# Kernel tuning notes

Hardware: AMD Instinct MI355X
Metric: run time of the kernel (lower is better)

The kernel has to match this reference:

```python
"""Two layers of a hybrid diffusion / flow-matching backbone over latent tokens.

Each layer: adaLN-modulated RMSNorm -> one combined input projection whose columns feed
(A) a bidirectional RG-LRU branch (centred depthwise conv, forward + backward real-gated
linear recurrences with separate gate/decay parameters, GeLU gate branch) and
(B) a multi-scale PoolFormer branch (four channel groups, centred windows 2/4/8/16,
mean minus token, per-group linear map, per-channel scale), plus two per-channel sigmoid
branch gates. Each branch is projected to D_MODEL, gated, summed, then one output projection.
Then an adaLN-modulated squared-ReLU MLP. Context tokens pass through the same weights,
modulated by c_ctx, and see only context; latent recurrences start from the final context
state of their direction. One final RMSNorm on the latent stream.

Inputs: x (B, SEQ, D), c (B, D), ctx (B, CTX_LEN, D), c_ctx (D,), per-layer parameters
stacked on a leading DEPTH axis. Output: (B, SEQ, D).
"""
import jax, jax.numpy as jnp
from jax import lax

D_MODEL = 1024
BATCH = 4
SEQ = 4096
DEPTH = 2

GRID_W = 64
CTX_LEN = 256
D_LRU = 1024
LRU_HEADS = 16
LRU_HEAD_DIM = D_LRU // LRU_HEADS
CONV_WIDTH = 4
CONV_PAD = (2, 1)
LRU_C = 8.0
D_POOL = 512
POOL_WINDOWS = (2, 4, 8, 16)
POOL_GROUP = D_POOL // len(POOL_WINDOWS)
D_FF = 4 * D_MODEL
N_BRANCH = 2
D_IN = 2 * D_LRU + D_POOL + N_BRANCH * D_MODEL
IN_SPLITS = (D_LRU, 2 * D_LRU, 2 * D_LRU + D_POOL)
N_MOD = 6
EPS = 1e-6


def rms_norm(x, g):
    xf = x.astype(jnp.float32)
    y = xf * lax.rsqrt(jnp.mean(xf * xf, axis=-1, keepdims=True) + EPS)
    return (y * g.astype(jnp.float32)).astype(x.dtype)


def modulate(x, g, shift, scale):
    return rms_norm(x, g) * (1.0 + scale[:, None, :]) + shift[:, None, :]


def depthwise_conv(u, w, b):
    y = lax.conv_general_dilated(
        u, w[:, None, :].astype(u.dtype), window_strides=(1,), padding=[CONV_PAD],
        dimension_numbers=('NWC', 'WIO', 'NWC'), feature_group_count=u.shape[-1])
    return y + b


def rglru_coeffs(uc, w_r, b_r, w_i, b_i, lam):
    bsz, L, _ = uc.shape
    uh = uc.reshape(bsz, L, LRU_HEADS, LRU_HEAD_DIM)
    r = jax.nn.sigmoid(jnp.einsum('blhd,hde->blhe', uh, w_r).reshape(bsz, L, D_LRU) + b_r)
    i = jax.nn.sigmoid(jnp.einsum('blhd,hde->blhe', uh, w_i).reshape(bsz, L, D_LRU) + b_i)
    log_a = -LRU_C * r.astype(jnp.float32) * jax.nn.softplus(-lam.astype(jnp.float32))
    a = jnp.exp(log_a)
    b = jnp.sqrt(-jnp.expm1(2.0 * log_a)) * (i * uc).astype(jnp.float32)
    return a, b


def linear_scan(a, b, h0, reverse):
    if reverse:
        a, b = jnp.flip(a, axis=1), jnp.flip(b, axis=1)
    b = b.at[:, 0].add(a[:, 0] * h0)

    def combine(e1, e2):
        a1, b1 = e1
        a2, b2 = e2
        return a1 * a2, a2 * b1 + b2

    _, h = lax.associative_scan(combine, (a, b), axis=1)
    if reverse:
        h = jnp.flip(h, axis=1)
    return h


def rglru_bidirectional(u_lat, u_ctx, conv_w, conv_b, w_r, b_r, w_i, b_i, lam):
    uc_l = depthwise_conv(u_lat, conv_w, conv_b)
    uc_c = depthwise_conv(u_ctx, conv_w, conv_b)
    h0 = jnp.zeros((u_ctx.shape[0], D_LRU), jnp.float32)
    out_l = jnp.zeros(uc_l.shape, jnp.float32)
    out_c = jnp.zeros(uc_c.shape, jnp.float32)
    for d, rev in enumerate((False, True)):
        a_c, b_c = rglru_coeffs(uc_c, w_r[d], b_r[d], w_i[d], b_i[d], lam[d])
        h_c = linear_scan(a_c, b_c, h0, rev)
        h_final = h_c[:, 0] if rev else h_c[:, -1]
        a_l, b_l = rglru_coeffs(uc_l, w_r[d], b_r[d], w_i[d], b_i[d], lam[d])
        out_l = out_l + linear_scan(a_l, b_l, h_final, rev)
        out_c = out_c + h_c
    return out_l.astype(u_lat.dtype), out_c.astype(u_ctx.dtype)


def pool_mixer(p, pool_w, pool_scale):
    L = p.shape[-2]
    pf = p.astype(jnp.float32)
    cs = jnp.concatenate([jnp.zeros_like(pf[..., :1, :]), jnp.cumsum(pf, axis=-2)], axis=-2)
    t = jnp.arange(L)
    groups = []
    for gi, w in enumerate(POOL_WINDOWS):
        sl = slice(gi * POOL_GROUP, (gi + 1) * POOL_GROUP)
        lo = jnp.clip(t - w // 2, 0, L)
        hi = jnp.clip(t + w - w // 2, 0, L)
        csg = cs[..., sl]
        mean = (jnp.take(csg, hi, axis=-2) - jnp.take(csg, lo, axis=-2)) / (hi - lo).astype(jnp.float32)[:, None]
        groups.append(mean - pf[..., sl])
    m = jnp.stack(groups, axis=-2)
    y = jnp.einsum('bnlgc,gce->bnlge', m.astype(p.dtype), pool_w)
    return y.reshape(p.shape) * pool_scale


def branch_merge(h_lru, g, p_mixed, gt, w_lru_out, w_pool_out, w_o):
    lru_out = (h_lru * jax.nn.gelu(g)) @ w_lru_out
    pool_out = p_mixed @ w_pool_out
    g_lru, g_pool = jnp.split(jax.nn.sigmoid(gt), N_BRANCH, axis=-1)
    return (g_lru * lru_out + g_pool * pool_out) @ w_o


def sq_relu_mlp(h, w1, w2):
    return jnp.square(jax.nn.relu(h @ w1)) @ w2


def setup_inputs(seed: int = 0) -> dict:
    key = jax.random.key(seed)
    ks = jax.random.split(key, 24)
    f32 = jnp.float32
    D, L_ = D_MODEL, DEPTH

    def nrm(k, shape, scale):
        return jax.random.normal(k, shape, f32) * scale

    u = jax.random.uniform(ks[15], (L_, 2, D_LRU), f32, minval=0.9, maxval=0.999)
    return {
        "x": nrm(ks[0], (BATCH, SEQ, D), 1.0),
        "c": nrm(ks[1], (BATCH, D), 1.0),
        "ctx": nrm(ks[2], (BATCH, CTX_LEN, D), 1.0),
        "c_ctx": nrm(ks[3], (D,), 1.0),
        "w_ada": nrm(ks[4], (L_, D, N_MOD * D), 0.5 * D ** -0.5),
        "b_ada": nrm(ks[5], (L_, N_MOD * D), 0.02),
        "norm1_g": 1.0 + nrm(ks[6], (L_, D), 0.05),
        "norm2_g": 1.0 + nrm(ks[7], (L_, D), 0.05),
        "w_in": nrm(ks[8], (L_, D, D_IN), D ** -0.5),
        "conv_w": nrm(ks[9], (L_, CONV_WIDTH, D_LRU), CONV_WIDTH ** -0.5),
        "conv_b": nrm(ks[10], (L_, D_LRU), 0.02),
        "lru_w_r": nrm(ks[11], (L_, 2, LRU_HEADS, LRU_HEAD_DIM, LRU_HEAD_DIM), LRU_HEAD_DIM ** -0.5),
        "lru_b_r": nrm(ks[12], (L_, 2, D_LRU), 0.02),
        "lru_w_i": nrm(ks[13], (L_, 2, LRU_HEADS, LRU_HEAD_DIM, LRU_HEAD_DIM), LRU_HEAD_DIM ** -0.5),
        "lru_b_i": nrm(ks[14], (L_, 2, D_LRU), 0.02),
        "lru_lambda": jnp.log(u) - jnp.log1p(-u),
        "w_lru_out": nrm(ks[16], (L_, D_LRU, D), D_LRU ** -0.5),
        "pool_w": nrm(ks[17], (L_, len(POOL_WINDOWS), POOL_GROUP, POOL_GROUP), POOL_GROUP ** -0.5),
        "pool_scale": 1.0 + nrm(ks[18], (L_, D_POOL), 0.1),
        "w_pool_out": nrm(ks[19], (L_, D_POOL, D), D_POOL ** -0.5),
        "w_o": nrm(ks[20], (L_, D, D), D ** -0.5),
        "mlp_w1": nrm(ks[21], (L_, D, D_FF), D ** -0.5),
        "mlp_w2": nrm(ks[22], (L_, D_FF, D), D_FF ** -0.5),
        "final_g": 1.0 + nrm(ks[23], (D,), 0.05),
    }


def reference(x, c, ctx, c_ctx, w_ada, b_ada, norm1_g, norm2_g, w_in, conv_w, conv_b,
              lru_w_r, lru_b_r, lru_w_i, lru_b_i, lru_lambda, w_lru_out, pool_w, pool_scale,
              w_pool_out, w_o, mlp_w1, mlp_w2, final_g):
    bsz, seq, _ = x.shape
    rows = seq // GRID_W
    silu_c = jax.nn.silu(c)
    silu_cc = jax.nn.silu(c_ctx)[None]
    for l in range(DEPTH):
        last = l == DEPTH - 1
        shift1, scale1, gate1, shift2, scale2, gate2 = jnp.split(silu_c @ w_ada[l] + b_ada[l], N_MOD, axis=-1)
        cshift1, cscale1, cgate1, cshift2, cscale2, cgate2 = jnp.split(silu_cc @ w_ada[l] + b_ada[l], N_MOD, axis=-1)

        h_l = modulate(x, norm1_g[l], shift1, scale1)
        h_c = modulate(ctx, norm1_g[l], cshift1, cscale1)
        u_l, g_l, p_l, gt_l = jnp.split(h_l @ w_in[l], IN_SPLITS, axis=-1)
        if last:
            u_c = h_c @ w_in[l][:, :D_LRU]
        else:
            u_c, g_c, p_c, gt_c = jnp.split(h_c @ w_in[l], IN_SPLITS, axis=-1)
        hl_lru, hc_lru = rglru_bidirectional(u_l, u_c, conv_w[l], conv_b[l], lru_w_r[l], lru_b_r[l],
                                             lru_w_i[l], lru_b_i[l], lru_lambda[l])
        pm_l = pool_mixer(p_l.reshape(bsz, rows, GRID_W, D_POOL), pool_w[l], pool_scale[l]).reshape(bsz, seq, D_POOL)
        y_l = branch_merge(hl_lru, g_l, pm_l, gt_l, w_lru_out[l], w_pool_out[l], w_o[l])
        x = x + gate1[:, None, :] * y_l
        x = x + gate2[:, None, :] * sq_relu_mlp(modulate(x, norm2_g[l], shift2, scale2), mlp_w1[l], mlp_w2[l])

        if not last:
            pm_c = pool_mixer(p_c[:, None], pool_w[l], pool_scale[l])[:, 0]
            y_c = branch_merge(hc_lru, g_c, pm_c, gt_c, w_lru_out[l], w_pool_out[l], w_o[l])
            ctx = ctx + cgate1[:, None, :] * y_c
            ctx = ctx + cgate2[:, None, :] * sq_relu_mlp(modulate(ctx, norm2_g[l], cshift2, cscale2), mlp_w1[l], mlp_w2[l])
    return rms_norm(x, final_g)
```

## Files before the change

### kernel.hip

```cpp
#include <hip/hip_runtime.h>
#include <hip/hip_cooperative_groups.h>
#include <cstdio>
#include <cstdint>
namespace cg = cooperative_groups;
#ifndef MK_PER_PHASE
#define MK_PER_PHASE 0
#endif
__device__ __forceinline__ int opaque_tid() { int t = threadIdx.x; asm volatile("" : "+v"(t) : : "memory"); return t; }
namespace pg8 {
#define PG8_LAS __attribute__((address_space(3)))
typedef unsigned short bf16_t;
typedef short bf16x8 __attribute__((ext_vector_type(8)));
typedef float f32x4 __attribute__((ext_vector_type(4)));
typedef unsigned u32x4 __attribute__((ext_vector_type(4)));
constexpr int BM = 256, BK = 64, HALF = 128, HTB = HALF * BK * 2  , STAGE_BYTES = 8 * HTB, NXCD = 8, WGM = 8;

__host__ __device__ __forceinline__ int lds_byte(int r, int c) { const int st = (r >> 4) * 2 + (c >> 5), rr = r & 15, cc = c & 31, ob = rr * 64 + cc * 2; return st * 1024 + (ob ^ (((ob >> 9) & 1) << 5)); }
__host__ __device__ __forceinline__ void stage_rc(int b, int& R, int& C) { const int st = b / 1024, sb = b % 1024, swz = sb ^ (((sb >> 9) & 1) << 5); R = (st >> 1) * 16 + swz / 64; C = (st & 1) * 32 + (swz % 64) / 2; }
__host__ __device__ __forceinline__ int perm32(int rho) { const int n = rho >> 4, i = rho & 15; return 8 * (i >> 2) + 4 * n + (i & 3); }

struct Unit { int pm, pn, kb, ks; };
struct Gemm { const bf16_t* A; const bf16_t* Bt; int M, N, K, ld; };

struct StaticOrder {
// ... 221 lines not shown
#pragma unroll
            for (int b = 0; b < 2; ++b)
#pragma unroll
                for (int m = 0; m < 4; ++m)
#pragma unroll
                    for (int n = 0; n < 2; ++n) acc[a][b][m][n] = (f32x4){0.f, 0.f, 0.f, 0.f};
        cur = nxt; cA = nA; cB = nB; ++ui;
        if constexpr (ALIGN_EPI) { if (wr == 1) PG8_BAR; }
    }
    PG8_WAIT_V(0);
    if constexpr (!ALIGN_EPI) { if (wr == 0) PG8_BAR; }
    PG8_BAR;
    if constexpr (Epi::AFTER_DRAIN) { E.fused(acc, cur, wr, wc, fr, fq, lds, wid, lane); S.done(cur); }
#undef PG8_SA
#undef PG8_SB
#undef PG8_STAGE
#undef PG8_LDA
#undef PG8_LDB
#undef PG8_MMA
#undef PG8_WAIT_V
#undef PG8_WAIT_L
#undef PG8_BAR
#undef PG8_SCHED
}
}
constexpr int D = 1024, NB = 4, SEQ = 4096, CTX = 256, DEPTH = 2;
constexpr int ML = NB * SEQ, MC = NB * CTX, MT = ML + MC;
constexpr int D_IN = 4608, D_POOL = 512, D_FF = 4096, MODW = 6 * D;
constexpr int TCH = 64;
constexpr int NSUB = TCH / 32, NCL = SEQ / TCH, NCC = CTX / TCH, NLAT = NB * NCL * 16, NCTX = NB * NCC * 16;
constexpr int NQ = NCC + NCL;
constexpr float EPS = 1e-6f;
constexpr size_t MiB = 1u << 20;
constexpr size_t WS_MOD = 0;
constexpr size_t WS_BAR = 256 * 1024;
constexpr size_t WS_SUMM = 244 * MiB;
constexpr size_t WS_CARRY = WS_SUMM + (size_t)NB * 2 * NQ * 2 * 1024 * 4;
constexpr size_t WS_XC = 4 * MiB;
constexpr size_t WS_WIN = 8 * MiB, WS_WLO = 17 * MiB, WS_WPO = 19 * MiB, WS_WO = 20 * MiB, WS_W1 = 22 * MiB, WS_W2 = 30 * MiB;
constexpr size_t WS_GW = 38 * MiB;
constexpr size_t WS_PW = 39 * MiB;
constexpr size_t WS_H = 40 * MiB;
constexpr size_t WS_U = 74 * MiB;
constexpr size_t WS_G = 108 * MiB;
constexpr size_t WS_P = 142 * MiB;
constexpr size_t WS_GT = 159 * MiB;
constexpr size_t WS_PM = 227 * MiB;
constexpr size_t WS_SLAB3 = WS_G;
constexpr size_t WS_SLAB5 = 210 * MiB;
constexpr size_t WS_F = WS_U;
constexpr size_t WS_END = 256 * MiB;
static_assert(WS_CARRY + (size_t)NB * 2 * NQ * 1024 * 4 <= 256 * MiB, "ws map (tail)");
static_assert(WS_F + (size_t)MT * D_FF * 2 <= WS_PM && WS_H + (size_t)MT * D * 2 <= WS_U && WS_GT + (size_t)MT * 2048 * 2 <= WS_PM, "ws map");
constexpr int LDS_BYTES = 148 * 1024, MISC_OFF = 147456;

#define LAS __attribute__((address_space(3)))
typedef unsigned short bf16;
typedef unsigned u32x4 __attribute__((ext_vector_type(4)));
typedef unsigned u32x2 __attribute__((ext_vector_type(2)));
typedef float f32x4 __attribute__((ext_vector_type(4)));
typedef float f32x16 __attribute__((ext_vector_type(16)));
typedef short bf16x8 __attribute__((ext_vector_type(8)));
using pg8::cvt_pk_bf16; using pg8::bf_lo; using pg8::bf_hi; using pg8::sigm;

struct Args { const float* in[24]; float* out; unsigned char* ws; int lo, hi; };
enum { I_X = 0, I_C, I_CTX, I_CCTX, I_WADA, I_BADA, I_N1G, I_N2G, I_WIN, I_CONVW, I_CONVB, I_WR, I_BR, I_WI, I_BI, I_LAM, I_WLO, I_POOLW, I_POOLS, I_WPO, I_WO, I_W1, I_W2, I_FG };

__device__ __forceinline__ float wave_sum(float v) {
#pragma unroll
    for (int o = 1; o < 64; o <<= 1) v += __shfl_xor(v, o);
    return v;
}
__device__ __forceinline__ float gelu_tanh(float x) { const float z = 0.7978845608f * (x + 0.044715f * x * x * x); const float e = __expf(2.f * z); return 0.5f * x * (2.f - 2.f * __builtin_amdgcn_rcpf(e + 1.f)); }

__device__ __forceinline__ void mod_item(const Args& a, LAS unsigned char* lds, int item) {
    const int tid = opaque_tid(), l = item / 96, cb = item % 96, cq = tid & 15, kg = tid >> 4;
    LAS float* s = (LAS float*)lds;
    LAS float* part = (LAS float*)(lds + 20480);
    const float* c = a.in[I_C]; const float* cc = a.in[I_CCTX];
    for (int i = tid; i < 5120; i += 512) { const int r = i >> 10, k = i & 1023; const float v = r < 4 ? c[r * 1024 + k] : cc[k]; s[i] = v * sigm(v); }
    __syncthreads();
    const float* W = a.in[I_WADA] + (size_t)l * D * MODW + cb * 64 + cq * 4;
    float acc[5][4];
#pragma unroll
    for (int r = 0; r < 5; ++r)
#pragma unroll
        for (int j = 0; j < 4; ++j) acc[r][j] = 0.f;
#pragma unroll 8
    for (int kk = 0; kk < 32; ++kk) { const int k = kg * 32 + kk; const f32x4 w = *(const f32x4*)(W + (size_t)k * MODW);
#pragma unroll
        for (int r = 0; r < 5; ++r) { const float sv = s[r * 1024 + k];
#pragma unroll
            for (int j = 0; j < 4; ++j) acc[r][j] += sv * w[j]; } }
#pragma unroll
    for (int r = 0; r < 5; ++r)
#pragma unroll
        for (int j = 0; j < 4; ++j) part[(kg * 5 + r) * 64 + cq * 4 + j] = acc[r][j];
    __syncthreads();
    if (tid < 320) { const int r = tid >> 6, col = tid & 63; float t = 0.f;
#pragma unroll 8
        for (int g = 0; g < 32; ++g) t += part[(g * 5 + r) * 64 + col];
        ((float*)(a.ws + WS_MOD))[(size_t)(l * 5 + r) * MODW + cb * 64 + col] = t + a.in[I_BADA][l * MODW + cb * 64 + col]; }
    __syncthreads();
}
__device__ __forceinline__ void transpose_item(const float* W, int K, int N, bf16* WT, LAS float* scr, int item, int lane) {
    const int nblk = N / 32, kb = item / nblk, nb = item % nblk, k0 = 64 * kb, n0 = 32 * nb;
#pragma unroll 8
// ... 13 lines not shown
    unsigned char* ws = a.ws;
    for (int it = gw; it < NIT; it += NGW) { int r = it;
        if (r < I_IN) { transpose_item(a.in[I_WIN] + (size_t)l * D * D_IN, D, D_IN, (bf16*)(ws + WS_WIN), scr, r, lane); continue; } r -= I_IN;
        if (r < I_LO) { transpose_item(a.in[I_WLO] + (size_t)l * D * D, D, D, (bf16*)(ws + WS_WLO), scr, r, lane); continue; } r -= I_LO;
        if (r < I_PO) { transpose_item(a.in[I_WPO] + (size_t)l * D_POOL * D, D_POOL, D, (bf16*)(ws + WS_WPO), scr, r, lane); continue; } r -= I_PO;
        if (r < I_O) { transpose_item(a.in[I_WO] + (size_t)l * D * D, D, D, (bf16*)(ws + WS_WO), scr, r, lane); continue; } r -= I_O;
        if (r < I_1) { transpose_item(a.in[I_W1] + (size_t)l * D * D_FF, D, D_FF, (bf16*)(ws + WS_W1), scr, r, lane); continue; } r -= I_1;
        transpose_item(a.in[I_W2] + (size_t)l * D_FF * D, D_FF, D, (bf16*)(ws + WS_W2), scr, r, lane); }
}
__device__ __forceinline__ void convert_small(const Args& a, LAS unsigned char* lds, int gw, int NGW, int wave, int lane) {
    LAS float* scr = (LAS float*)(lds + wave * 16384);
    for (int it = gw; it < 256 + 64; it += NGW) {
        if (it < 256) { const int mi = it >> 1, sub = it & 1, h = mi & 15, ri = (mi >> 4) & 1, ld = mi >> 5;
            const float* src = a.in[ri ? I_WI : I_WR] + ((size_t)ld * 16 + h) * 4096;
            transpose_item(src, 64, 64, (bf16*)(a.ws + WS_GW) + ((size_t)(ld * 2 + ri) * 16 + h) * 4096, scr, sub, lane); }
        else { const int r = it - 256, mi = r >> 3, sub = r & 7;
            transpose_item(a.in[I_POOLW] + (size_t)mi * 16384, 128, 128, (bf16*)(a.ws + WS_PW) + (size_t)mi * 16384, scr, sub, lane); }
    }
}
__device__ __forceinline__ void norm_rows(const float* xl, const float* xc, bf16* H, const float* gvec, const float* mod  , int shift_i, int scale_i, int nrows, int gw, int NGW, int lane,
                                          const float* slab = nullptr, const float* sgate = nullptr, float* xcw = nullptr) {
    for (int m = gw; m < nrows; m += NGW) {
        const float* xr = m < ML ? xl + (size_t)m * D : xc + (size_t)(m - ML) * D; const int r = m < ML ? (m >> 12) : 4;
        const f32x4* x4 = (const f32x4*)xr + lane; f32x4 v[4]; float ss = 0.f;
#pragma unroll
        for (int j = 0; j < 4; ++j) v[j] = x4[64 * j];
        if (slab != nullptr && m >= ML) {
            const f32x4* s4 = (const f32x4*)(slab + (size_t)(m - ML) * D) + lane; const f32x4* g4s = (const f32x4*)sgate + lane;
#pragma unroll
            for (int j = 0; j < 4; ++j) { const f32x4 t = (s4[64 * j] + s4[64 * j + 262144]) + (s4[64 * j + 2 * 262144] + s4[64 * j + 3 * 262144]); v[j] = v[j] + g4s[64 * j] * t; }
            if (xcw != nullptr) { f32x4* w4 = (f32x4*)(xcw + (size_t)(m - ML) * D) + lane;
#pragma unroll
                for (int j = 0; j < 4; ++j) w4[64 * j] = v[j]; } }
#pragma unroll
        for (int j = 0; j < 4; ++j) ss += (v[j].x * v[j].x + v[j].y * v[j].y) + (v[j].z * v[j].z + v[j].w * v[j].w);
        const float rstd = 1.0f / sqrtf(wave_sum(ss) * (1.f / D) + EPS);
        const f32x4* g4 = (const f32x4*)gvec + lane; const f32x4* sc4 = (const f32x4*)(mod + (size_t)r * MODW + scale_i * D) + lane; const f32x4* sh4 = (const f32x4*)(mod + (size_t)r * MODW + shift_i * D) + lane;
        u32x2* o = (u32x2*)(H + (size_t)m * D) + lane;
#pragma unroll
        for (int j = 0; j < 4; ++j) { const f32x4 h = v[j] * rstd * g4[64 * j] * (1.0f + sc4[64 * j]) + sh4[64 * j]; u32x2 w; w.x = cvt_pk_bf16(h.x, h.y); w.y = cvt_pk_bf16(h.z, h.w); o[64 * j] = w; }
    }
}
__device__ __forceinline__ void final_rows(float* x, const float* gvec, int gw, int NGW, int lane) {
    for (int m = gw; m < ML; m += NGW) {
        f32x4* x4 = (f32x4*)(x + (size_t)m * D) + lane; f32x4 v[4]; float ss = 0.f;
#pragma unroll
        for (int j = 0; j < 4; ++j) { v[j] = x4[64 * j]; ss += (v[j].x * v[j].x + v[j].y * v[j].y) + (v[j].z * v[j].z + v[j].w * v[j].w); }
        const float rstd = 1.0f / sqrtf(wave_sum(ss) * (1.f / D) + EPS);
        const f32x4* g4 = (const f32x4*)gvec + lane;
#pragma unroll
        for (int j = 0; j < 4; ++j) x4[64 * j] = v[j] * rstd * g4[64 * j];
    }
}
constexpr int SCW_WAVE = 18432;
template <bool PASSB, int DIR>
__device__ __forceinline__ void scan_sweep(const Args& a, LAS unsigned char* wl, int l, int b, int q, int h, int seqbase, int L, int t0, int lane) {
    const int l31 = lane & 31, lh = lane >> 5, ld = l * 2 + DIR;
    const bf16* U = (const bf16*)(a.ws + WS_U) + (size_t)seqbase * D + h * 64 + lh * 8;
    const LAS float* cwl = (const LAS float*)(wl + 16384);
    { const bf16* g0 = (const bf16*)(a.ws + WS_GW) + (size_t)((ld * 2 + 0) * 16 + h) * 4096; const bf16* g1 = (const bf16*)(a.ws + WS_GW) + (size_t)((ld * 2 + 1) * 16 + h) * 4096;
      u32x4 v0[8], v1[8];
#pragma unroll
      for (int p = 0; p < 8; ++p) { v0[p] = *(const u32x4*)(g0 + (p * 64 + lane) * 8); v1[p] = *(const u32x4*)(g1 + (p * 64 + lane) * 8); }
#pragma unroll
      for (int p = 0; p < 8; ++p) { const int piece = p * 64 + lane, row = piece >> 3, c = piece & 7, off = row * 128 + ((c ^ (row & 7)) * 16);
          *(LAS u32x4*)(wl + off) = v0[p]; *(LAS u32x4*)(wl + 8192 + off) = v1[p]; } }
    float brr[2], bii[2], sp[2], s[2], AT[2];
#pragma unroll
    for (int nb = 0; nb < 2; ++nb) { const int ch = h * 64 + nb * 32 + l31;
        brr[nb] = a.in[I_BR][ld * D + ch]; bii[nb] = a.in[I_BI][ld * D + ch];
        const float lam = a.in[I_LAM][ld * D + ch]; sp[nb] = fmaxf(-lam, 0.f) + log1pf(__expf(-fabsf(lam)));
        AT[nb] = 1.f; s[nb] = PASSB ? ((const float*)(a.ws + WS_CARRY))[(size_t)((b * 2 + DIR) * NQ + q) * 1024 + ch] : 0.f; }
    asm volatile("s_waitcnt lgkmcnt(0)" ::: "memory"); __builtin_amdgcn_wave_barrier();
    u32x4 ur[4][4];
#define LOADU(tokv) do { _Pragma("unroll") for (int j_ = 0; j_ < 4; ++j_) { const int tc_ = min(max((tokv) - 2 + j_, 0), L - 1); \
        _Pragma("unroll") for (int ks_ = 0; ks_ < 4; ++ks_) ur[ks_][j_] = *(const u32x4*)(U + (size_t)tc_ * D + ks_ * 16); } } while (0)
#ifndef SCAN_PREFETCH
#define SCAN_PREFETCH 0
#endif
    if (SCAN_PREFETCH) LOADU(t0 + (DIR ? (NSUB - 1) * 32 : 0) + l31);
#pragma unroll 1
    for (int k = 0; k < NSUB; ++k) {
        const int tsub = t0 + (DIR ? NSUB - 1 - k : k) * 32, tok = tsub + l31;
        bf16x8 af[4];
        if (!SCAN_PREFETCH) { LOADU(tok); __builtin_amdgcn_sched_barrier(0); }
#pragma unroll
        for (int ks = 0; ks < 4; ++ks) { const int c0 = ks * 16 + lh * 8;
            f32x4 u0 = *(const LAS f32x4*)(cwl + 256 + c0), u1 = *(const LAS f32x4*)(cwl + 256 + c0 + 4);
#pragma unroll
            for (int j = 0; j < 4; ++j) { const int tt = tok - 2 + j; const bool ok = (tt >= 0 && tt < L); u32x4 uv = ur[ks][j];
                uv.x = ok ? uv.x : 0u; uv.y = ok ? uv.y : 0u; uv.z = ok ? uv.z : 0u; uv.w = ok ? uv.w : 0u;
                const f32x4 w0 = *(const LAS f32x4*)(cwl + j * 64 + c0), w1 = *(const LAS f32x4*)(cwl + j * 64 + c0 + 4);
                u0.x = fmaf(w0.x, bf_lo(uv.x), u0.x); u0.y = fmaf(w0.y, bf_hi(uv.x), u0.y); u0.z = fmaf(w0.z, bf_lo(uv.y), u0.z); u0.w = fmaf(w0.w, bf_hi(uv.y), u0.w);
                u1.x = fmaf(w1.x, bf_lo(uv.z), u1.x); u1.y = fmaf(w1.y, bf_hi(uv.z), u1.y); u1.z = fmaf(w1.z, bf_lo(uv.w), u1.z); u1.w = fmaf(w1.w, bf_hi(uv.w), u1.w); }
            u32x4 o; o.x = cvt_pk_bf16(u0.x, u0.y); o.y = cvt_pk_bf16(u0.z, u0.w); o.z = cvt_pk_bf16(u1.x, u1.y); o.w = cvt_pk_bf16(u1.z, u1.w);
            af[ks] = __builtin_bit_cast(bf16x8, o); }
        __builtin_amdgcn_sched_barrier(0);
        if (SCAN_PREFETCH) { const int kn = k < NSUB - 1 ? k + 1 : k; LOADU(t0 + (DIR ? NSUB - 1 - kn : kn) * 32 + l31); }
        __builtin_amdgcn_sched_barrier(0);
#pragma unroll
        for (int nb = 0; nb < 2; ++nb) {
            __builtin_amdgcn_sched_barrier(0);
            const size_t cbase = (size_t)(seqbase + tsub + 4 * lh) * D + h * 64 + nb * 32 + l31;
            bf16* HL = (bf16*)(a.ws + WS_H) + cbase; const bf16* Gp = (const bf16*)(a.ws + WS_G) + cbase;
            float hfv[16], gv[16];
            if (PASSB && DIR == 1) {
#pragma unroll
                for (int reg = 0; reg < 16; ++reg) { const size_t o = (size_t)(8 * (reg >> 2) + (reg & 3)) * D; hfv[reg] = __uint_as_float((unsigned)HL[o] << 16); gv[reg] = __uint_as_float((unsigned)Gp[o] << 16); } }
            f32x16 ar, ai, au;
#pragma unroll
            for (int i = 0; i < 16; ++i) { ar[i] = 0.f; ai[i] = 0.f; au[i] = 0.f; }
            const int row = nb * 32 + l31;
#pragma unroll
            for (int ks = 0; ks < 4; ++ks) {
                const int idx = row - (ks * 16 + lh * 8);
                const unsigned one = (idx >= 0 && idx < 8) ? (0x3F80u << ((idx & 1) * 16)) : 0u; const int dw = idx >> 1;
                u32x4 idv; idv.x = dw == 0 ? one : 0u; idv.y = dw == 1 ? one : 0u; idv.z = dw == 2 ? one : 0u; idv.w = dw == 3 ? one : 0u;
                const int woff = row * 128 + (((ks * 2 + lh) ^ (row & 7)) * 16);
                const bf16x8 wr = *(const LAS bf16x8*)(wl + woff), wi = *(const LAS bf16x8*)(wl + 8192 + woff);
                ar = __builtin_amdgcn_mfma_f32_32x32x16_bf16(af[ks], wr, ar, 0, 0, 0);
                ai = __builtin_amdgcn_mfma_f32_32x32x16_bf16(af[ks], wi, ai, 0, 0, 0);
                au = __builtin_amdgcn_mfma_f32_32x32x16_bf16(af[ks], __builtin_bit_cast(bf16x8, idv), au, 0, 0, 0); }
#pragma unroll
            for (int reg = 0; reg < 16; ++reg) { const float r = sigm(ar[reg] + brr[nb]), ig = sigm(ai[reg] + bii[nb]);
                const float av = __expf(-8.0f * r * sp[nb]), mult = __builtin_amdgcn_sqrtf(fmaxf(1.0f - av * av, 0.f));
                ar[reg] = av; ai[reg] = mult * ig * au[reg]; }
            float gA[4], gB[4], pA[4], pB[4], sIn[4];
#pragma unroll
            for (int gi = 0; gi < 4; ++gi) { const int j0 = DIR ? 3 : 0; float A = ar[4 * gi + j0], B = ai[4 * gi + j0];
#pragma unroll
                for (int jj = 1; jj < 4; ++jj) { const int j = DIR ? 3 - jj : jj; B = ar[4 * gi + j] * B + ai[4 * gi + j]; A *= ar[4 * gi + j]; }
                gA[gi] = A; gB[gi] = B; }
#pragma unroll
            for (int gi = 0; gi < 4; ++gi) { pA[gi] = __shfl_xor(gA[gi], 32); pB[gi] = __shfl_xor(gB[gi], 32); sIn[gi] = 0.f; }
            float st = s[nb];
#pragma unroll
            for (int g = 0; g < 8; ++g) { const int gg = DIR ? 7 - g : g, gi = gg >> 1; const bool own = (lh == (gg & 1));
                const float Ag = own ? gA[gi] : pA[gi], Bg = own ? gB[gi] : pB[gi];
                sIn[gi] = own ? st : sIn[gi]; st = Ag * st + Bg; if (!PASSB) AT[nb] *= Ag; }
            s[nb] = st;
            if (PASSB) {
#pragma unroll
                for (int gi = 0; gi < 4; ++gi) { float hc = sIn[gi];
#pragma unroll
                    for (int jj = 0; jj < 4; ++jj) { const int j = DIR ? 3 - jj : jj, reg = 4 * gi + j; hc = ar[reg] * hc + ai[reg];
                        const size_t o = (size_t)(8 * gi + j) * D;
                        if (DIR == 0) HL[o] = (bf16)(cvt_pk_bf16(hc, 0.f) & 0xffffu);
                        else HL[o] = (bf16)(cvt_pk_bf16((hfv[reg] + hc) * gelu_tanh(gv[reg]), 0.f) & 0xffffu); } }
            }
        }
    }
#undef LOADU
    if (!PASSB) {
#pragma unroll
        for (int nb = 0; nb < 2; ++nb) { float* sm = (float*)(a.ws + WS_SUMM) + ((size_t)((b * 2 + DIR) * NQ + q) * 2) * 1024 + h * 64 + nb * 32 + l31;
            if (lh == 0) { sm[0] = AT[nb]; sm[1024] = s[nb]; } }
    }
    asm volatile("s_waitcnt lgkmcnt(0)" ::: "memory"); __builtin_amdgcn_wave_barrier();
}
template <bool PASSB>
__device__ __forceinline__ void scan_task(const Args& a, LAS unsigned char* lds, int l, int item, int wave, int lane) {
    int b, chunk, h, seqbase, L, q;
    if (item < NLAT) { b = item / (NCL * 16); const int rem = item % (NCL * 16); chunk = rem >> 4; h = rem & 15; seqbase = b * SEQ; L = SEQ; q = NCC + chunk; }
    else { const int it = item - NLAT; b = it / (NCC * 16); const int rem = it % (NCC * 16); chunk = rem >> 4; h = rem & 15; seqbase = ML + b * CTX; L = CTX; q = chunk; }
    LAS unsigned char* wl = lds + wave * SCW_WAVE; LAS float* cwl = (LAS float*)(wl + 16384);
    { const float* cw = a.in[I_CONVW] + (size_t)l * 4 * D + h * 64;
#pragma unroll
      for (int j = 0; j < 4; ++j) cwl[j * 64 + lane] = cw[j * D + lane];
      cwl[256 + lane] = a.in[I_CONVB][l * D + h * 64 + lane]; }
    scan_sweep<PASSB, 0>(a, wl, l, b, q, h, seqbase, L, chunk * TCH, lane);
    scan_sweep<PASSB, 1>(a, wl, l, b, q, h, seqbase, L, chunk * TCH, lane);
}
__device__ __forceinline__ void carry_phase(const Args& a) {
    const float* sm = (const float*)(a.ws + WS_SUMM); float* cr = (float*)(a.ws + WS_CARRY);
    const int tid = opaque_tid();
    for (int idx = blockIdx.x * 64 + tid; tid < 64 && idx < NB * 2 * 1024; idx += gridDim.x * 64) {
        const int chn = idx & 1023, bd = idx >> 10, dir = bd & 1;
        const float* s0 = sm + (size_t)bd * NQ * 2048 + chn; float* c0 = cr + (size_t)bd * NQ * 1024 + chn;
        float hs = 0.f;
#pragma unroll 2
        for (int k = 0; k < NQ; ++k) { int q;
            if (dir == 0) q = k; else q = (k < NCC) ? NCC - 1 - k : (NQ - 1 - (k - NCC));
            c0[(size_t)q * 1024] = hs; hs = s0[(size_t)q * 2048] * hs + s0[(size_t)q * 2048 + 1024]; }
    }
}
constexpr int PL_PF = 0  , PL_MB = 40960  , PL_MROW = 272;
__device__ __forceinline__ void pool_item(const Args& a, LAS unsigned char* lds, int l, int item) {
    const int tid = opaque_tid(), lane = tid & 63, wave = __builtin_amdgcn_readfirstlane(tid >> 6);
    int g, R0, L, t0;
    if (item < 1024) { g = item & 3; R0 = (item >> 2) * 64; L = 64; t0 = 0; }
    else { const int it = item - 1024; g = it & 3; const int blk = (it >> 2) & 3, b = it >> 4; R0 = ML + b * CTX; L = CTX; t0 = blk * 64; }
    const bf16* P = (const bf16*)(a.ws + WS_P); LAS float* pf = (LAS float*)(lds + PL_PF);
    for (int idx = tid; idx < 1280; idx += 512) { const int row = idx >> 4, c8 = (idx & 15) * 8, tt = t0 - 8 + row;
        if (tt >= 0 && tt < L) { const u32x4 v = *(const u32x4*)(P + (size_t)(R0 + tt) * D_POOL + g * 128 + c8);
            *(LAS f32x4*)(pf + row * 128 + c8) = (f32x4){bf_lo(v.x), bf_hi(v.x), bf_lo(v.y), bf_hi(v.y)}; *(LAS f32x4*)(pf + row * 128 + c8 + 4) = (f32x4){bf_lo(v.z), bf_hi(v.z), bf_lo(v.w), bf_hi(v.w)}; } }
    __syncthreads();
    { const int c = tid & 127, tq = tid >> 7, hw = 1 << g;
      for (int k = 0; k < 16; ++k) { const int t = tq * 16 + k, tt = t0 + t; const int lo = max(tt - hw, 0), hi = min(tt + hw, L); float s = 0.f;
#pragma unroll
          for (int u = 0; u < 16; ++u) { const int uu = min(lo + u, hi - 1); const float v = pf[(uu - t0 + 8) * 128 + c]; s += (lo + u < hi) ? v : 0.f; }
          const float mval = s / (float)(hi - lo) - pf[(t + 8) * 128 + c];
          *(LAS unsigned short*)(lds + PL_MB + t * PL_MROW + c * 2) = (unsigned short)(cvt_pk_bf16(mval, 0.f) & 0xffffu); } }
    __syncthreads();
    { const int mblk = wave & 1, nblk = wave >> 1, l31 = lane & 31, lh = lane >> 5, e = nblk * 32 + l31;
      const bf16* pw = (const bf16*)(a.ws + WS_PW) + ((size_t)(l * 4 + g) * 128 + e) * 128 + lh * 8;
      f32x16 acc;
#pragma unroll
      for (int i = 0; i < 16; ++i) acc[i] = 0.f;
#pragma unroll
      for (int ks = 0; ks < 8; ++ks) { const bf16x8 af = *(const LAS bf16x8*)(lds + PL_MB + (mblk * 32 + l31) * PL_MROW + (ks * 16 + lh * 8) * 2); const bf16x8 bw = *(const bf16x8*)(pw + ks * 16);
          acc = __builtin_amdgcn_mfma_f32_32x32x16_bf16(af, bw, acc, 0, 0, 0); }
      const float scl = a.in[I_POOLS][l * D_POOL + g * 128 + e];
      bf16* PM = (bf16*)(a.ws + WS_PM) + (size_t)(R0 + t0) * D_POOL + g * 128 + e;
#pragma unroll
      for (int reg = 0; reg < 16; ++reg) { const int t = mblk * 32 + (reg & 3) + 8 * (reg >> 2) + 4 * lh; PM[(size_t)t * D_POOL] = (bf16)(cvt_pk_bf16(acc[reg] * scl, 0.f) & 0xffffu); } }
    __syncthreads();
}
#define XB_TMO      128
#define XB_XCNT(j)  (256  + 64 * (j))
#define XB_XSUB(j)  (1280 + 64 * (j))
#define XB_XGEN(j)  (2304 + 64 * (j))
#define XB_TOP      3328
#define XB_TOPGEN   3392
#define XCD_BAR_WORDS 3456
#define XB_SPIN_CAP (1u << 18)

__device__ __forceinline__ unsigned xb_ld(unsigned* p)              { return __hip_atomic_load(p, __ATOMIC_RELAXED, __HIP_MEMORY_SCOPE_AGENT); }
__device__ __forceinline__ unsigned xb_add(unsigned* p, unsigned v) { return __hip_atomic_fetch_add(p, v, __ATOMIC_RELAXED, __HIP_MEMORY_SCOPE_AGENT); }
__device__ __forceinline__ unsigned xb_xcc_id() { return (unsigned)__builtin_amdgcn_s_getreg((3 << 11) | 20) & 0xFu; }
#define XB_SPIN(cond, bar) do { unsigned _sp = 0; while (cond) { __builtin_amdgcn_s_sleep(1); \
    if ((++_sp & 255u) == 0u) { if (xb_ld(&(bar)[XB_TMO])) break; if (_sp > XB_SPIN_CAP) { atomicAdd(&(bar)[XB_TMO], 1u); break; } } } } while (0)

struct XcdBarrier {
    unsigned* bar; unsigned x;
    volatile LAS unsigned* st;
};

__device__ __forceinline__ XcdBarrier xcd_barrier_post(unsigned* bar, volatile LAS unsigned* st) {
    XcdBarrier b; b.bar = bar; b.x = xb_xcc_id(); b.st = st;
    if (threadIdx.x == 0) (void)xb_add(&bar[XB_XCNT(b.x)], 1u);
    return b;
}
__device__ __forceinline__ void xcd_barrier_complete(unsigned* bar, unsigned x, unsigned& nloc, unsigned& nx) {
    const unsigned G = gridDim.x * gridDim.y * gridDim.z;
    unsigned sum, cnt, mine, sp = 0u;
    for (;;) {
        sum = 0u; cnt = 0u; mine = 0u;
#pragma unroll
        for (unsigned j = 0; j < 16; ++j) { const unsigned c = xb_ld(&bar[XB_XCNT(j)]); sum += c; cnt += (c > 0u) ? 1u : 0u; mine = (j == x) ? c : mine; }
        if (sum == G) break;
        __builtin_amdgcn_s_sleep(1);
        if ((++sp & 255u) == 0u) { if (xb_ld(&bar[XB_TMO])) break; if (sp > XB_SPIN_CAP) { atomicAdd(&bar[XB_TMO], 1u); break; } }
    }
    nloc = mine > 0u ? mine : 1u; nx = cnt > 0u ? cnt : 1u;
}

__device__ __forceinline__ void xcd_barrier(const XcdBarrier& b) {
    asm volatile("s_waitcnt vmcnt(0)" ::: "memory");
    __syncthreads();
    if (threadIdx.x == 0) {
        unsigned* bar = b.bar;
        __builtin_amdgcn_s_waitcnt(0);
        unsigned nloc = b.st[0], nx = b.st[1];
        if (nloc == 0u) { xcd_barrier_complete(bar, b.x, nloc, nx); b.st[0] = nloc; b.st[1] = nx; }
        const unsigned old = xb_add(&bar[XB_XSUB(b.x)], 1u);
        const unsigned gen = old / nloc;
        if (old + 1u == (gen + 1u) * nloc) {
            __builtin_amdgcn_fence(__ATOMIC_RELEASE, "agent");
            asm volatile("s_waitcnt vmcnt(0)" ::: "memory");
            const unsigned og = xb_add(&bar[XB_TOP], 1u);
            const unsigned tg = og / nx;
            if (og + 1u == (tg + 1u) * nx) xb_add(&bar[XB_TOPGEN], 1u);
            else XB_SPIN(xb_ld(&bar[XB_TOPGEN]) == tg, bar);
            __builtin_amdgcn_fence(__ATOMIC_ACQUIRE, "agent");
            xb_add(&bar[XB_XGEN(b.x)], 1u);
            asm volatile("s_waitcnt vmcnt(0)" ::: "memory");
        } else {
            XB_SPIN(xb_ld(&bar[XB_XGEN(b.x)]) == gen, bar);
            __builtin_amdgcn_fence(__ATOMIC_ACQUIRE, "agent");
            asm volatile("s_waitcnt vmcnt(0)" ::: "memory");
        }
    }
    __syncthreads();
}

constexpr int NPHASE = 22;
__global__ void __launch_bounds__(512, 2) mk_fwd(Args a) {
    extern __shared__ __attribute__((aligned(16))) unsigned char lds_raw[];
    LAS unsigned char* lds = (LAS unsigned char*)lds_raw;
    cg::grid_group grid = cg::this_grid();
    volatile LAS unsigned* MISC = (volatile LAS unsigned*)(lds + MISC_OFF);
    if (threadIdx.x < 64) MISC[threadIdx.x] = 0u;
    __syncthreads();
    XcdBarrier xbar; xbar.bar = (unsigned*)(a.ws + WS_BAR); xbar.x = 0; xbar.st = MISC + 8;
    if (a.hi - a.lo > 1) xbar = xcd_barrier_post((unsigned*)(a.ws + WS_BAR), MISC + 8);
    const int G = gridDim.x, bx = blockIdx.x, NGW = G * 8;
#define WL() const int tid_ = opaque_tid(), lane = tid_ & 63, wave = __builtin_amdgcn_readfirstlane(tid_ >> 6), gw = bx * 8 + wave
    const int lo = a.lo, hi = a.hi;
    unsigned char* ws = a.ws;
    float* MOD = (float*)(ws + WS_MOD); float* XC = (float*)(ws + WS_XC);
    bf16* Hb = (bf16*)(ws + WS_H); bf16* Ub = (bf16*)(ws + WS_U); bf16* Gb = (bf16*)(ws + WS_G); bf16* Pb = (bf16*)(ws + WS_P); bf16* GTb = (bf16*)(ws + WS_GT); bf16* PMb = (bf16*)(ws + WS_PM); bf16* Fb = (bf16*)(ws + WS_F);
#ifndef PH_MASK
#define PH_MASK 0xfff
#endif
#define IN(k) (lo <= (k) && (k) < hi)
#define ON(b) ((PH_MASK >> (b)) & 1)
#ifndef REP_MASK
#define REP_MASK 0
#endif
#define REPS(b) for (int rep_ = 0; rep_ < 1 + ((REP_MASK >> (b)) & 1); ++rep_)
#ifndef SYNC_REP
#define SYNC_REP 1
#endif
#define SEAM(k) do { if (IN(k) && IN((k) + 1)) for (int sr_ = 0; sr_ < SYNC_REP; ++sr_) { if ((k) == 0) grid.sync(); else xcd_barrier(xbar); } } while (0)
    if (ON(0) && IN(0)) REPS(0) {
        for (int it = bx; it < 192; it += G) mod_item(a, lds, it);
        WL();
        convert_small(a, lds, gw, NGW, wave, lane);
        convert_big(a, lds, 0, gw, NGW, wave, lane);
    }
    SEAM(0);
#pragma unroll 1
    for (int l = 0; l < DEPTH; ++l) {
        const int pb = 1 + 10 * l; const bool last = (l == DEPTH - 1);
        const float* modl = MOD + (size_t)l * 5 * MODW;
        const float* xsrcL = l == 0 ? a.in[I_X] : a.out; const float* xsrcC = l == 0 ? a.in[I_CTX] : XC;
        const int Mrest = last ? ML : MT;
        if (ON(1) && IN(pb + 0)) REPS(1) {
            WL();
            if (l > 0) convert_big(a, lds, l, gw, NGW, wave, lane);
            norm_rows(xsrcL, xsrcC, Hb, a.in[I_N1G] + l * D, modl, 0, 1, MT, gw, NGW, lane, l > 0 ? (const float*)(ws + WS_SLAB5) : nullptr, MOD + 4 * MODW + 5 * D  , nullptr);
        }
        SEAM(pb + 0);
        if (ON(2) && IN(pb + 1)) REPS(2) {
            pg8::Gemm g{Hb, (const bf16*)(ws + WS_WIN), MT, D_IN, D, D}; pg8::StaticOrder S; S.init(MT, D_IN, G, bx);
            pg8::EpiSplit E{Ub, Gb, Pb, GTb};
            pg8::gemm_phase<pg8::EpiSplit, pg8::StaticOrder, true, true>(lds, g, S, E);
        }
        SEAM(pb + 1);
        if (ON(3) && IN(pb + 2)) REPS(3) {
            const int npool = last ? 1024 : 1088;
            { WL(); const int nit = NLAT + NCTX, nfull = (nit / NGW) * NGW;
              for (int it = gw; it < nfull; it += NGW) scan_task<false>(a, lds, l, it, wave, lane);
              { const int j = wave * G + bx; if (j < nit - nfull) scan_task<false>(a, lds, l, nfull + j, wave, lane); } }
            __syncthreads();
            for (int it = bx; it < npool; it += G) pool_item(a, lds, l, it);
        }
        SEAM(pb + 2);
        if (ON(4) && IN(pb + 3)) REPS(4) carry_phase(a);
        SEAM(pb + 3);
        if (ON(5) && IN(pb + 4)) REPS(5) { WL(); const int nit = last ? NLAT : NLAT + NCTX, nfull = (nit / NGW) * NGW;
            for (int it = gw; it < nfull; it += NGW) scan_task<true>(a, lds, l, it, wave, lane);
            { const int j = wave * G + bx; if (j < nit - nfull) scan_task<true>(a, lds, l, nfull + j, wave, lane); } }
        SEAM(pb + 4);
        if (ON(6) && IN(pb + 5)) REPS(6) {
            { pg8::Gemm g{PMb, (const bf16*)(ws + WS_WPO), Mrest, D, D_POOL, D_POOL}; pg8::StaticOrder S; S.init(Mrest, D, G, bx);
              pg8::EpiGate<0> E{Ub, GTb}; pg8::gemm_phase<pg8::EpiGate<0>, pg8::StaticOrder, true, true>(lds, g, S, E); }
            { pg8::Gemm g{Hb, (const bf16*)(ws + WS_WLO), Mrest, D, D, D}; pg8::StaticOrder S; S.init(Mrest, D, G, bx);
              pg8::EpiGate<1> E{Ub, GTb}; pg8::gemm_phase<pg8::EpiGate<1>, pg8::StaticOrder, true, true>(lds, g, S, E); }
        }
        SEAM(pb + 5);
        if (ON(7) && IN(pb + 6)) {
            { pg8::Gemm g{Ub, (const bf16*)(ws + WS_WO), ML, D, D, D}; pg8::StaticOrder S; S.init(ML, D, G, bx);
              pg8::EpiRes E{xsrcL, xsrcC, a.out, XC, modl + 2 * D};
              pg8::gemm_phase<pg8::EpiRes, pg8::StaticOrder, true, true>(lds, g, S, E); }
            if (!last) {
              int ksl = 256; asm volatile("" : "+s"(ksl));
              pg8::Gemm g{Ub + (size_t)ML * D, (const bf16*)(ws + WS_WO), MC, D, ksl, D}; pg8::SplitOrder S; S.init(MC, D, D, ksl, G, bx);
              pg8::EpiSlab E{(float*)(ws + WS_SLAB3)};
              pg8::gemm_phase<pg8::EpiSlab, pg8::SplitOrder, true, true>(lds, g, S, E); }
        }
        SEAM(pb + 6);
        if (ON(8) && IN(pb + 7)) REPS(8) { WL(); norm_rows(a.out, l == 0 ? a.in[I_CTX] : XC, Hb, a.in[I_N2G] + l * D, modl, 3, 4, Mrest, gw, NGW, lane, l == 0 ? (const float*)(ws + WS_SLAB3) : nullptr, modl + 4 * MODW + 2 * D  , XC); }
        SEAM(pb + 7);
        if (ON(9) && IN(pb + 8)) REPS(9) {
            pg8::Gemm g{Hb, (const bf16*)(ws + WS_W1), Mrest, D_FF, D, D}; pg8::StaticOrder S; S.init(Mrest, D_FF, G, bx);
            pg8::EpiSqRelu E{Fb, D_FF};
            pg8::gemm_phase<pg8::EpiSqRelu, pg8::StaticOrder, true, true>(lds, g, S, E);
        }
        SEAM(pb + 8);
        if (ON(10) && IN(pb + 9)) {
            { pg8::Gemm g{Fb, (const bf16*)(ws + WS_W2), ML, D, D_FF, D_FF}; pg8::StaticOrder S; S.init(ML, D, G, bx);
              pg8::EpiRes E{a.out, XC, a.out, XC, modl + 5 * D};
              pg8::gemm_phase<pg8::EpiRes, pg8::StaticOrder, true, true>(lds, g, S, E); }
            if (!last) {
              int ksl = 1024; asm volatile("" : "+s"(ksl));
              pg8::Gemm g{Fb + (size_t)ML * D_FF, (const bf16*)(ws + WS_W2), MC, D, ksl, D_FF}; pg8::SplitOrder S; S.init(MC, D, D_FF, ksl, G, bx);
              pg8::EpiSlab E{(float*)(ws + WS_SLAB5)};
              pg8::gemm_phase<pg8::EpiSlab, pg8::SplitOrder, true, true>(lds, g, S, E); }
        }
        SEAM(pb + 9);
    }
    if (ON(11) && IN(21)) { WL(); final_rows(a.out, a.in[I_FG], gw, NGW, lane); }
#undef IN
#undef SEAM
}

extern "C" void kernel_launch(void* const* d_in, const int* in_sizes, int n_in, void* d_out, int out_size, void* d_ws, size_t ws_size, hipStream_t stream) {
    static int grid = 0;
    if (grid == 0) {
        if (n_in != 24 || out_size != ML * D || ws_size < WS_END) { fprintf(stderr, "kernel_launch: unexpected shapes (n_in %d, out %d, ws %zu)\n", n_in, out_size, ws_size); grid = -1; return; }
        int dev = 0, cus = 0, per_cu = 0;
        if (hipGetDevice(&dev) != hipSuccess || hipDeviceGetAttribute(&cus, hipDeviceAttributeMultiprocessorCount, dev) != hipSuccess) { grid = -1; return; }
        if (hipFuncSetAttribute((const void*)mk_fwd, hipFuncAttributeMaxDynamicSharedMemorySize, LDS_BYTES) != hipSuccess) { fprintf(stderr, "kernel_launch: hipFuncSetAttribute failed\n"); grid = -1; return; }
        if (hipOccupancyMaxActiveBlocksPerMultiprocessor(&per_cu, (const void*)mk_fwd, 512, LDS_BYTES) != hipSuccess || per_cu < 1) { fprintf(stderr, "kernel_launch: occupancy query says %d\n", per_cu); per_cu = 1; }
        (void)hipGetLastError();
// ... 17 lines not shown
```

Baseline: 1.989 ms.

## Keep forward scan outputs in registers and coalesce scan/pool stores via LDS

In the second RG-LRU pass, the forward-direction outputs for each 32-token sub-block are now held in a per-wave register queue. The backward sweep consumes them from registers instead of writing bf16 to global memory and reading them back. Gate values and the final outputs are staged through a small per-wave LDS tile so global loads and stores become 16-byte coalesced rows rather than strided 2-byte accesses. The pool-mixer output gets the same LDS staging. The gate math moves to exp2/rcp intrinsics with prescaled constants, and the identity MFMA now runs only for the relevant k-slices. LDS per wave grows, and the large register arrays risk spills or lower occupancy. The SEAM macro now always uses the XCD barrier, calling grid.sync only when a.hi < 0, and the scan loops are restructured.

After: 1.832 ms. -7.9%, faster.

```diff
diff --git a/kernel.hip b/kernel.hip
--- a/kernel.hip
+++ b/kernel.hip
@@ -297,7 +297,7 @@
 constexpr size_t WS_END = 256 * MiB;
 static_assert(WS_CARRY + (size_t)NB * 2 * NQ * 1024 * 4 <= 256 * MiB, "ws map (tail)");
 static_assert(WS_F + (size_t)MT * D_FF * 2 <= WS_PM && WS_H + (size_t)MT * D * 2 <= WS_U && WS_GT + (size_t)MT * 2048 * 2 <= WS_PM, "ws map");
-constexpr int LDS_BYTES = 148 * 1024, MISC_OFF = 147456;
+constexpr int LDS_BYTES = 8 * 19456 + 256, MISC_OFF = 8 * 19456;
 
 #define LAS __attribute__((address_space(3)))
 typedef unsigned short bf16;
@@ -417,9 +417,10 @@
         for (int j = 0; j < 4; ++j) x4[64 * j] = v[j] * rstd * g4[64 * j];
     }
 }
-constexpr int SCW_WAVE = 18432;
+constexpr int SCW_WAVE = 19456, SCW_TILE = 17664;
+constexpr int SCW_WAVE_OLD = 18432;
 template <bool PASSB, int DIR>
-__device__ __forceinline__ void scan_sweep(const Args& a, LAS unsigned char* wl, int l, int b, int q, int h, int seqbase, int L, int t0, int lane) {
+__device__ __forceinline__ void scan_sweep(const Args& a, LAS unsigned char* wl, int l, int b, int q, int h, int seqbase, int L, int t0, int lane, unsigned (&st)[NSUB][16]) {
     const int l31 = lane & 31, lh = lane >> 5, ld = l * 2 + DIR;
     const bf16* U = (const bf16*)(a.ws + WS_U) + (size_t)seqbase * D + h * 64 + lh * 8;
     const LAS float* cwl = (const LAS float*)(wl + 16384);
@@ -433,8 +434,8 @@
     float brr[2], bii[2], sp[2], s[2], AT[2];
 #pragma unroll
     for (int nb = 0; nb < 2; ++nb) { const int ch = h * 64 + nb * 32 + l31;
-        brr[nb] = a.in[I_BR][ld * D + ch]; bii[nb] = a.in[I_BI][ld * D + ch];
-        const float lam = a.in[I_LAM][ld * D + ch]; sp[nb] = fmaxf(-lam, 0.f) + log1pf(__expf(-fabsf(lam)));
+        brr[nb] = -1.44269504f * a.in[I_BR][ld * D + ch]; bii[nb] = -1.44269504f * a.in[I_BI][ld * D + ch];
+        const float lam = a.in[I_LAM][ld * D + ch]; sp[nb] = (-8.0f * 1.44269504f) * (fmaxf(-lam, 0.f) + log1pf(__expf(-fabsf(lam))));
         AT[nb] = 1.f; s[nb] = PASSB ? ((const float*)(a.ws + WS_CARRY))[(size_t)((b * 2 + DIR) * NQ + q) * 1024 + ch] : 0.f; }
     asm volatile("s_waitcnt lgkmcnt(0)" ::: "memory"); __builtin_amdgcn_wave_barrier();
     u32x4 ur[4][4];
@@ -463,6 +464,25 @@
         __builtin_amdgcn_sched_barrier(0);
         if (SCAN_PREFETCH) { const int kn = k < NSUB - 1 ? k + 1 : k; LOADU(t0 + (DIR ? NSUB - 1 - kn : kn) * 32 + l31); }
         __builtin_amdgcn_sched_barrier(0);
+        unsigned cur[16];
+        if (PASSB && DIR == 1) {
+#pragma unroll
+            for (int i = 0; i < 16; ++i) { cur[i] = st[0][i];
+#pragma unroll
+                for (int d = 0; d + 1 < NSUB; ++d) st[d][i] = st[d + 1][i]; } }
+        float gall[2][16]; unsigned outp[2][8];
+        LAS unsigned char* tile = wl + SCW_TILE; const int r8 = lane >> 3, c8 = lane & 7;
+        if (PASSB && DIR == 1) {
+            const bf16* Grow = (const bf16*)(a.ws + WS_G) + (size_t)(seqbase + tsub + r8) * D + h * 64 + c8 * 8;
+            u32x4 gq[4];
+#pragma unroll
+            for (int gi = 0; gi < 4; ++gi) gq[gi] = *(const u32x4*)(Grow + (size_t)(8 * gi) * D);
+#pragma unroll
+            for (int gi = 0; gi < 4; ++gi) { *(LAS u32x4*)(tile + r8 * 128 + c8 * 16) = gq[gi];
+#pragma unroll
+                for (int nb2 = 0; nb2 < 2; ++nb2)
+#pragma unroll
+                    for (int j = 0; j < 4; ++j) gall[nb2][4 * gi + j] = __uint_as_float((unsigned)(*(const LAS unsigned short*)(tile + (4 * lh + j) * 128 + (nb2 * 32 + l31) * 2)) << 16); } }
 #pragma unroll
         for (int nb = 0; nb < 2; ++nb) {
             __builtin_amdgcn_sched_barrier(0);
@@ -471,7 +491,8 @@
             float hfv[16], gv[16];
             if (PASSB && DIR == 1) {
 #pragma unroll
-                for (int reg = 0; reg < 16; ++reg) { const size_t o = (size_t)(8 * (reg >> 2) + (reg & 3)) * D; hfv[reg] = __uint_as_float((unsigned)HL[o] << 16); gv[reg] = __uint_as_float((unsigned)Gp[o] << 16); } }
+                for (int reg = 0; reg < 16; ++reg) { gv[reg] = gall[nb][reg];
+                    hfv[reg] = (reg & 1) ? bf_hi(cur[nb * 8 + (reg >> 1)]) : bf_lo(cur[nb * 8 + (reg >> 1)]); } }
             f32x16 ar, ai, au;
 #pragma unroll
             for (int i = 0; i < 16; ++i) { ar[i] = 0.f; ai[i] = 0.f; au[i] = 0.f; }
@@ -485,11 +506,13 @@
                 const bf16x8 wr = *(const LAS bf16x8*)(wl + woff), wi = *(const LAS bf16x8*)(wl + 8192 + woff);
                 ar = __builtin_amdgcn_mfma_f32_32x32x16_bf16(af[ks], wr, ar, 0, 0, 0);
                 ai = __builtin_amdgcn_mfma_f32_32x32x16_bf16(af[ks], wi, ai, 0, 0, 0);
-                au = __builtin_amdgcn_mfma_f32_32x32x16_bf16(af[ks], __builtin_bit_cast(bf16x8, idv), au, 0, 0, 0); }
-#pragma unroll
-            for (int reg = 0; reg < 16; ++reg) { const float r = sigm(ar[reg] + brr[nb]), ig = sigm(ai[reg] + bii[nb]);
-                const float av = __expf(-8.0f * r * sp[nb]), mult = __builtin_amdgcn_sqrtf(fmaxf(1.0f - av * av, 0.f));
-                ar[reg] = av; ai[reg] = mult * ig * au[reg]; }
+                if ((ks >> 1) == nb) au = __builtin_amdgcn_mfma_f32_32x32x16_bf16(af[ks], __builtin_bit_cast(bf16x8, idv), au, 0, 0, 0); }
+#pragma unroll
+            for (int reg = 0; reg < 16; ++reg) {
+                const float r = __builtin_amdgcn_rcpf(1.0f + __builtin_amdgcn_exp2f(fmaf(ar[reg], -1.44269504f, brr[nb])));
+                const float ig = __builtin_amdgcn_rcpf(1.0f + __builtin_amdgcn_exp2f(fmaf(ai[reg], -1.44269504f, bii[nb])));
+                const float av = __builtin_amdgcn_exp2f(r * sp[nb]), mult = __builtin_amdgcn_sqrtf(fmaf(-av, av, 1.0f));
+                ar[reg] = av; ai[reg] = (mult * ig) * au[reg]; }
             float gA[4], gB[4], pA[4], pB[4], sIn[4];
 #pragma unroll
             for (int gi = 0; gi < 4; ++gi) { const int j0 = DIR ? 3 : 0; float A = ar[4 * gi + j0], B = ai[4 * gi + j0];
@@ -510,10 +533,29 @@
 #pragma unroll
                     for (int jj = 0; jj < 4; ++jj) { const int j = DIR ? 3 - jj : jj, reg = 4 * gi + j; hc = ar[reg] * hc + ai[reg];
                         const size_t o = (size_t)(8 * gi + j) * D;
-                        if (DIR == 0) HL[o] = (bf16)(cvt_pk_bf16(hc, 0.f) & 0xffffu);
-                        else HL[o] = (bf16)(cvt_pk_bf16((hfv[reg] + hc) * gelu_tanh(gv[reg]), 0.f) & 0xffffu); } }
+                        if (DIR == 0) ar[reg] = hc;
+                        else ar[reg] = (hfv[reg] + hc) * gelu_tanh(gv[reg]); } }
+#pragma unroll
+                for (int p = 0; p < 8; ++p) { const unsigned pk = cvt_pk_bf16(ar[2 * p], ar[2 * p + 1]); if (DIR == 0) cur[nb * 8 + p] = pk; else outp[nb][p] = pk; }
             }
         }
+        if (PASSB && DIR == 0) {
+#pragma unroll
+            for (int i = 0; i < 16; ++i) {
+#pragma unroll
+                for (int d = NSUB - 1; d > 0; --d) st[d][i] = st[d - 1][i];
+                st[0][i] = cur[i]; } }
+        if (PASSB && DIR == 1) {
+            bf16* HLrow = (bf16*)(a.ws + WS_H) + (size_t)(seqbase + tsub + r8) * D + h * 64 + c8 * 8;
+#pragma unroll
+            for (int gi = 0; gi < 4; ++gi) {
+#pragma unroll
+                for (int nb2 = 0; nb2 < 2; ++nb2)
+#pragma unroll
+                    for (int j = 0; j < 4; ++j) { const unsigned pk = outp[nb2][2 * gi + (j >> 1)];
+                        *(LAS unsigned short*)(tile + (4 * lh + j) * 128 + (nb2 * 32 + l31) * 2) = (unsigned short)((j & 1) ? (pk >> 16) : (pk & 0xffffu)); }
+                const u32x4 row = *(const LAS u32x4*)(tile + r8 * 128 + c8 * 16);
+                *(u32x4*)(HLrow + (size_t)(8 * gi) * D) = row; } }
     }
 #undef LOADU
     if (!PASSB) {
@@ -533,8 +575,13 @@
 #pragma unroll
       for (int j = 0; j < 4; ++j) cwl[j * 64 + lane] = cw[j * D + lane];
       cwl[256 + lane] = a.in[I_CONVB][l * D + h * 64 + lane]; }
-    scan_sweep<PASSB, 0>(a, wl, l, b, q, h, seqbase, L, chunk * TCH, lane);
-    scan_sweep<PASSB, 1>(a, wl, l, b, q, h, seqbase, L, chunk * TCH, lane);
+    unsigned st[NSUB][16];
+#pragma unroll
+    for (int d = 0; d < NSUB; ++d)
+#pragma unroll
+        for (int i = 0; i < 16; ++i) st[d][i] = 0u;
+    scan_sweep<PASSB, 0>(a, wl, l, b, q, h, seqbase, L, chunk * TCH, lane, st);
+    scan_sweep<PASSB, 1>(a, wl, l, b, q, h, seqbase, L, chunk * TCH, lane, st);
 }
 __device__ __forceinline__ void carry_phase(const Args& a) {
     const float* sm = (const float*)(a.ws + WS_SUMM); float* cr = (float*)(a.ws + WS_CARRY);
@@ -576,9 +623,14 @@
       for (int ks = 0; ks < 8; ++ks) { const bf16x8 af = *(const LAS bf16x8*)(lds + PL_MB + (mblk * 32 + l31) * PL_MROW + (ks * 16 + lh * 8) * 2); const bf16x8 bw = *(const bf16x8*)(pw + ks * 16);
           acc = __builtin_amdgcn_mfma_f32_32x32x16_bf16(af, bw, acc, 0, 0, 0); }
       const float scl = a.in[I_POOLS][l * D_POOL + g * 128 + e];
-      bf16* PM = (bf16*)(a.ws + WS_PM) + (size_t)(R0 + t0) * D_POOL + g * 128 + e;
-#pragma unroll
-      for (int reg = 0; reg < 16; ++reg) { const int t = mblk * 32 + (reg & 3) + 8 * (reg >> 2) + 4 * lh; PM[(size_t)t * D_POOL] = (bf16)(cvt_pk_bf16(acc[reg] * scl, 0.f) & 0xffffu); } }
+      LAS unsigned short* ot = (LAS unsigned short*)(lds + PL_PF);
+#pragma unroll
+      for (int reg = 0; reg < 16; ++reg) { const int t = mblk * 32 + (reg & 3) + 8 * (reg >> 2) + 4 * lh; ot[t * 128 + e] = (unsigned short)cvt_pk_bf16(acc[reg] * scl, 0.f); } }
+    __syncthreads();
+    { bf16* PM = (bf16*)(a.ws + WS_PM) + (size_t)(R0 + t0) * D_POOL + g * 128;
+#pragma unroll
+      for (int i = 0; i < 2; ++i) { const int idx = tid + 512 * i, row = idx >> 4, c16 = idx & 15;
+          *(u32x4*)(PM + (size_t)row * D_POOL + c16 * 8) = *(const LAS u32x4*)(lds + PL_PF + row * 256 + c16 * 16); } }
     __syncthreads();
 }
 #define XB_TMO      128
@@ -677,7 +729,7 @@
 #ifndef SYNC_REP
 #define SYNC_REP 1
 #endif
-#define SEAM(k) do { if (IN(k) && IN((k) + 1)) for (int sr_ = 0; sr_ < SYNC_REP; ++sr_) { if ((k) == 0) grid.sync(); else xcd_barrier(xbar); } } while (0)
+#define SEAM(k) do { if (IN(k) && IN((k) + 1)) for (int sr_ = 0; sr_ < SYNC_REP; ++sr_) { if (a.hi < 0) grid.sync(); xcd_barrier(xbar); } } while (0)
     if (ON(0) && IN(0)) REPS(0) {
         for (int it = bx; it < 192; it += G) mod_item(a, lds, it);
         WL();
@@ -706,8 +758,8 @@
         if (ON(3) && IN(pb + 2)) REPS(3) {
             const int npool = last ? 1024 : 1088;
             { WL(); const int nit = NLAT + NCTX, nfull = (nit / NGW) * NGW;
-              for (int it = gw; it < nfull; it += NGW) scan_task<false>(a, lds, l, it, wave, lane);
-              { const int j = wave * G + bx; if (j < nit - nfull) scan_task<false>(a, lds, l, nfull + j, wave, lane); } }
+              for (int r = 0;; ++r) { const int it = (r * NGW < nfull) ? r * NGW + gw : nfull + wave * G + bx; if (r * NGW > nfull || it >= nit) break;
+                  scan_task<false>(a, lds, l, it, wave, lane); } }
             __syncthreads();
             for (int it = bx; it < npool; it += G) pool_item(a, lds, l, it);
         }
@@ -715,8 +767,8 @@
         if (ON(4) && IN(pb + 3)) REPS(4) carry_phase(a);
         SEAM(pb + 3);
         if (ON(5) && IN(pb + 4)) REPS(5) { WL(); const int nit = last ? NLAT : NLAT + NCTX, nfull = (nit / NGW) * NGW;
-            for (int it = gw; it < nfull; it += NGW) scan_task<true>(a, lds, l, it, wave, lane);
-            { const int j = wave * G + bx; if (j < nit - nfull) scan_task<true>(a, lds, l, nfull + j, wave, lane); } }
+            for (int r = 0;; ++r) { const int it = (r * NGW < nfull) ? r * NGW + gw : nfull + wave * G + bx; if (r * NGW > nfull || it >= nit) break;
+                scan_task<true>(a, lds, l, it, wave, lane); } }
         SEAM(pb + 4);
         if (ON(6) && IN(pb + 5)) REPS(6) {
             { pg8::Gemm g{PMb, (const bf16*)(ws + WS_WPO), Mrest, D, D_POOL, D_POOL}; pg8::StaticOrder S; S.init(Mrest, D, G, bx);
```
